# Optimization experiments

Hardware: AMD Instinct MI355X
Metric: run time of the kernel (lower is better)

Reference implementation:

```python
"""One inference step of a 2-layer hybrid diffusion / flow-matching backbone.

Layer pattern (interleaved, M = 2 token mixers, each widened with a SiLU gate
path Mamba-block style, so each layer is a single adaLN-modulated sub-layer):
  layer 0: Fourier token mixer (FNet-style real 2-D DFT over (positions, group channels),
           4 channel groups), gated, output projection
  layer 1: windowed grouped-query attention (+-128 tokens) with learned per-head sink
           logit, QK-norm, 2-D axial rotary on latent tokens, gated, output projection

Context (un-noised prefix, modulated by c_ctx) reads only context; latent tokens read
their latent neighbourhood plus all context keys in one softmax (attention layer);
the Fourier mixer treats context and latent as two separate sequences.

Inputs:
  x_prompt   (BATCH, SEQ, D_MODEL)              context tokens of new requests
  x_sample   (DEC_BATCH, DEC_SEQ, D_MODEL)      noisy latent tokens (grid, GRID_W wide)
  cache_k_l1 (DEC_BATCH, PAST_LEN, N_KV_HEADS, HEAD_DIM)  cached context keys, layer 1
  cache_v_l1 (DEC_BATCH, PAST_LEN, N_KV_HEADS, HEAD_DIM)  cached context values, layer 1
  c          (DEC_BATCH, D_MODEL)               conditioning vector of latent requests
  c_ctx      (D_MODEL,)                         learned conditioning vector for context
  + per-layer weights.
Output tuple:
  (y_prompt (BATCH, SEQ, D_MODEL),
   y_sample (DEC_BATCH, DEC_SEQ, D_MODEL),
   new_k_l1 (BATCH, SEQ, N_KV_HEADS, HEAD_DIM),
   new_v_l1 (BATCH, SEQ, N_KV_HEADS, HEAD_DIM))
"""
import jax, jax.numpy as jnp
from jax import lax

D_MODEL = 1024
BATCH = 16
SEQ = 256
DEPTH = 2
DEC_BATCH = 2
DEC_SEQ = 1024
PAST_LEN = 256

GRID_W = 64
N_MIXERS = 2
BRANCH_WIDTH = D_MODEL
N_FOURIER_GROUPS = 4
HEAD_DIM = 64
N_HEADS = BRANCH_WIDTH // HEAD_DIM
N_KV_HEADS = 4
GQA_GROUP = N_HEADS // N_KV_HEADS
KV_WIDTH = N_KV_HEADS * HEAD_DIM
WINDOW = 128
BLOCK = 128
ROPE_THETA = 10000.0
EPS = 1e-6
NEG_INF = -1e30


def rms_norm(x, w):
    xf = x.astype(jnp.float32)
    y = xf * lax.rsqrt(jnp.mean(xf * xf, axis=-1, keepdims=True) + EPS)
    return (y * w.astype(jnp.float32)).astype(x.dtype)


def modulation(cond, w_mod, b_mod):
    m = jax.nn.silu(cond) @ w_mod + b_mod
    shift, scale, gate = jnp.split(m[:, None, :], 3, axis=-1)
    return shift, scale, gate


def modulated_norm(x, cond, norm_w, w_mod, b_mod):
    shift, scale, gate = modulation(cond, w_mod, b_mod)
    return rms_norm(x, norm_w) * (1 + scale) + shift, gate


def fourier_mix(u):
    b, s, e = u.shape
    ug = u.astype(jnp.float32).reshape(b, s, N_FOURIER_GROUPS, e // N_FOURIER_GROUPS)
    f = jnp.fft.fft2(ug, axes=(1, 3), norm="ortho")
    return jnp.real(f).reshape(b, s, e).astype(u.dtype)


def fourier_layer(x, cond, norm_w, w_mod, b_mod, w_in, w_out):
    h, gate = modulated_norm(x, cond, norm_w, w_mod, b_mod)
    u, z = jnp.split(h @ w_in, 2, axis=-1)
    y = fourier_mix(u) * jax.nn.silu(z)
    return x + gate * (y @ w_out)


def attn_project(h, w_in, q_norm_w, k_norm_w):
    b, s, _ = h.shape
    q, k, v, z = jnp.split(h @ w_in, [BRANCH_WIDTH, BRANCH_WIDTH + KV_WIDTH,
                                      BRANCH_WIDTH + 2 * KV_WIDTH], axis=-1)
    q = rms_norm(q.reshape(b, s, N_KV_HEADS, GQA_GROUP, HEAD_DIM), q_norm_w)
    k = rms_norm(k.reshape(b, s, N_KV_HEADS, HEAD_DIM), k_norm_w)
    v = v.reshape(b, s, N_KV_HEADS, HEAD_DIM)
    return q, k, v, z


def axial_rope_tables(s):
    rows = s // GRID_W
    row = jnp.repeat(jnp.arange(rows, dtype=jnp.float32), GRID_W)
    col = jnp.tile(jnp.arange(GRID_W, dtype=jnp.float32), rows)
    n_freq = HEAD_DIM // 4
    inv = ROPE_THETA ** (-jnp.arange(n_freq, dtype=jnp.float32) / n_freq)
    ang = jnp.concatenate([row[:, None] * inv, col[:, None] * inv], axis=-1)
    return jnp.cos(ang), jnp.sin(ang)


def apply_rope(x, cos, sin):
    shp = (cos.shape[0],) + (1,) * (x.ndim - 3) + (cos.shape[1],)
    c, s_ = cos.reshape(shp), sin.reshape(shp)
    xf = x.astype(jnp.float32)
    x1, x2 = jnp.split(xf, 2, axis=-1)
    return jnp.concatenate([x1 * c - x2 * s_, x1 * s_ + x2 * c], axis=-1).astype(x.dtype)


def sink_softmax(scores, sink):
    s_col = jnp.broadcast_to(sink.astype(jnp.float32).reshape(N_KV_HEADS, GQA_GROUP, 1, 1),
                             scores.shape[:-1] + (1,))
    p = jax.nn.softmax(jnp.concatenate([scores, s_col], axis=-1), axis=-1)
    return p[..., :-1]


def context_attention(q, k, v, sink):
    b, s = q.shape[:2]
    nq = s // BLOCK
    scale = HEAD_DIM ** -0.5
    qb = jnp.moveaxis(q.reshape(b, nq, BLOCK, N_KV_HEADS, GQA_GROUP, HEAD_DIM), 1, 0)
    kf, vf = k.astype(jnp.float32), v.astype(jnp.float32)

    def one_block(qi):
        sc = jnp.einsum("bqkgd,bjkd->bkgqj", qi.astype(jnp.float32), kf) * scale
        p = sink_softmax(sc, sink)
        return jnp.einsum("bkgqj,bjkd->bqkgd", p, vf)

    o = lax.map(one_block, qb)
    return jnp.moveaxis(o, 0, 1).reshape(b, s, BRANCH_WIDTH).astype(q.dtype)


def latent_attention(q, k, v, k_ctx, v_ctx, sink):
    b, s = q.shape[:2]
    nb = s // BLOCK
    scale = HEAD_DIM ** -0.5
    pad = ((0, 0), (BLOCK, BLOCK), (0, 0), (0, 0))
    kp = jnp.pad(k.astype(jnp.float32), pad).reshape(b, nb + 2, BLOCK, N_KV_HEADS, HEAD_DIM)
    vp = jnp.pad(v.astype(jnp.float32), pad).reshape(b, nb + 2, BLOCK, N_KV_HEADS, HEAD_DIM)
    kb = jnp.concatenate([kp[:, :-2], kp[:, 1:-1], kp[:, 2:]], axis=2)
    vb = jnp.concatenate([vp[:, :-2], vp[:, 1:-1], vp[:, 2:]], axis=2)
    qb = q.astype(jnp.float32).reshape(b, nb, BLOCK, N_KV_HEADS, GQA_GROUP, HEAD_DIM)
    kc, vc = k_ctx.astype(jnp.float32), v_ctx.astype(jnp.float32)

    s_loc = jnp.einsum("bnqkgd,bnjkd->bnkgqj", qb, kb) * scale
    n_i = jnp.arange(nb)[:, None, None]
    q_i = jnp.arange(BLOCK)[None, :, None]
    k_j = jnp.arange(3 * BLOCK)[None, None, :]
    kpos = n_i * BLOCK + k_j - BLOCK
    qpos = n_i * BLOCK + q_i
    valid = (jnp.abs(kpos - qpos) <= WINDOW) & (kpos >= 0) & (kpos < s)
    s_loc = jnp.where(valid[None, :, None, None], s_loc, NEG_INF)
    s_ctx = jnp.einsum("bnqkgd,bjkd->bnkgqj", qb, kc) * scale

    p = sink_softmax(jnp.concatenate([s_loc, s_ctx], axis=-1), sink)
    p_loc, p_ctx = p[..., :3 * BLOCK], p[..., 3 * BLOCK:]
    o = (jnp.einsum("bnkgqj,bnjkd->bnqkgd", p_loc, vb)
         + jnp.einsum("bnkgqj,bjkd->bnqkgd", p_ctx, vc))
    return o.reshape(b, s, BRANCH_WIDTH).astype(q.dtype)


def attn_layer_context(x, cond, norm_w, w_mod, b_mod, w_in, q_norm_w, k_norm_w, sink, w_out):
    h, gate = modulated_norm(x, cond, norm_w, w_mod, b_mod)
    q, k, v, z = attn_project(h, w_in, q_norm_w, k_norm_w)
    o = context_attention(q, k, v, sink)
    return x + gate * ((o * jax.nn.silu(z)) @ w_out), k, v


def attn_layer_latent(x, cond, k_ctx, v_ctx, norm_w, w_mod, b_mod, w_in, q_norm_w, k_norm_w,
                      sink, w_out):
    h, gate = modulated_norm(x, cond, norm_w, w_mod, b_mod)
    q, k, v, z = attn_project(h, w_in, q_norm_w, k_norm_w)
    cos, sin = axial_rope_tables(x.shape[1])
    q, k = apply_rope(q, cos, sin), apply_rope(k, cos, sin)
    o = latent_attention(q, k, v, k_ctx, v_ctx, sink)
    return x + gate * ((o * jax.nn.silu(z)) @ w_out)


def setup_inputs(seed: int = 0) -> dict:
    key = jax.random.key(seed)
    ks = jax.random.split(key, 24)
    f32 = jnp.float32
    D, E = D_MODEL, BRANCH_WIDTH
    nrm = lambda k, shape, s: jax.random.normal(k, shape, f32) * s
    return {
        "x_prompt": nrm(ks[0], (BATCH, SEQ, D), 1.0),
        "x_sample": nrm(ks[1], (DEC_BATCH, DEC_SEQ, D), 1.0),
        "cache_k_l1": nrm(ks[2], (DEC_BATCH, PAST_LEN, N_KV_HEADS, HEAD_DIM), 1.0),
        "cache_v_l1": nrm(ks[3], (DEC_BATCH, PAST_LEN, N_KV_HEADS, HEAD_DIM), 1.0),
        "c": nrm(ks[4], (DEC_BATCH, D), 1.0),
        "c_ctx": nrm(ks[5], (D,), 1.0),
        "norm_w_l0": 1.0 + nrm(ks[6], (D,), 0.02),
        "w_mod_l0": nrm(ks[7], (D, 3 * D), 0.5 * D ** -0.5),
        "b_mod_l0": nrm(ks[8], (3 * D,), 0.02),
        "w_in_l0": nrm(ks[9], (D, 2 * E), D ** -0.5),
        "w_out_l0": nrm(ks[10], (E, D), E ** -0.5),
        "norm_w_l1": 1.0 + nrm(ks[11], (D,), 0.02),
        "w_mod_l1": nrm(ks[12], (D, 3 * D), 0.5 * D ** -0.5),
        "b_mod_l1": nrm(ks[13], (3 * D,), 0.02),
        "w_in_l1": nrm(ks[14], (D, 2 * E + 2 * KV_WIDTH), D ** -0.5),
        "q_norm_w_l1": 1.0 + nrm(ks[15], (HEAD_DIM,), 0.02),
        "k_norm_w_l1": 1.0 + nrm(ks[16], (HEAD_DIM,), 0.02),
        "sink_l1": nrm(ks[17], (N_HEADS,), 0.5),
        "w_out_l1": nrm(ks[18], (E, D), E ** -0.5),
    }


def reference(x_prompt, x_sample, cache_k_l1, cache_v_l1, c, c_ctx,
              norm_w_l0, w_mod_l0, b_mod_l0, w_in_l0, w_out_l0,
              norm_w_l1, w_mod_l1, b_mod_l1, w_in_l1, q_norm_w_l1, k_norm_w_l1, sink_l1,
              w_out_l1):
    fourier_params = (norm_w_l0, w_mod_l0, b_mod_l0, w_in_l0, w_out_l0)
    attn_params = (norm_w_l1, w_mod_l1, b_mod_l1, w_in_l1, q_norm_w_l1, k_norm_w_l1, sink_l1,
                   w_out_l1)
    layer_params = (fourier_params, attn_params)
    cond_ctx = c_ctx[None, :]
    xp, xs = x_prompt, x_sample
    new_k_l1, new_v_l1 = None, None
    for i in range(DEPTH):
        p = layer_params[i]
        if i % N_MIXERS == 0:
            xp = fourier_layer(xp, cond_ctx, *p)
            xs = fourier_layer(xs, c, *p)
        else:
            xp, new_k_l1, new_v_l1 = attn_layer_context(xp, cond_ctx, *p)
            xs = attn_layer_latent(xs, c, cache_k_l1, cache_v_l1, *p)
    return (xp, xs, new_k_l1, new_v_l1)
```

## Files before the change

### kernel.hip

```cpp
#include <hip/hip_runtime.h>
#include <hip/hip_cooperative_groups.h>
#include <stdint.h>
#include <cstdio>
namespace cg = cooperative_groups;

#ifndef SINGLE_LAUNCH
#define SINGLE_LAUNCH 1
#endif

typedef unsigned short bf16_t;
typedef short bf16x8 __attribute__((ext_vector_type(8)));
typedef float f32x16 __attribute__((ext_vector_type(16)));
typedef float f32x4 __attribute__((ext_vector_type(4)));
typedef unsigned u32x4 __attribute__((ext_vector_type(4)));
typedef unsigned u32x2 __attribute__((ext_vector_type(2)));
#define DEVI __device__ __forceinline__

constexpr int NTOK = 6144, NCTX = 4096, D = 1024;
constexpr float EPSV = 1e-6f;
constexpr float LOG2E = 1.4426950408889634f;

constexpr size_t WS_MOD = 0;
constexpr size_t WS_WT0IN = 1 << 20;
constexpr size_t WS_WT0OUT = WS_WT0IN + (size_t)2048 * 1024 * 2;
constexpr size_t WS_WT1IN = WS_WT0OUT + (size_t)1024 * 1024 * 2;
constexpr size_t WS_WT1OUT = WS_WT1IN + (size_t)2560 * 1024 * 2;
constexpr size_t WS_TW256 = WS_WT1OUT + (size_t)1024 * 1024 * 2;
constexpr size_t WS_TS256 = WS_TW256 + (size_t)512 * 256 * 2;
constexpr size_t WS_TS1024 = WS_TS256 + (size_t)256 * 512 * 2;
constexpr size_t WS_ROPEC = WS_TS1024 + (size_t)1024 * 2048 * 2;
constexpr size_t WS_ROPES = WS_ROPEC + (size_t)1024 * 32 * 4;
constexpr size_t WS_KC = WS_ROPES + (size_t)1024 * 32 * 4;
constexpr size_t WS_VCT = WS_KC + (size_t)2 * 256 * 256 * 2;
constexpr size_t WS_H = WS_VCT + (size_t)2 * 256 * 256 * 2;
constexpr size_t WS_U = WS_H + (size_t)NTOK * D * 2;
constexpr size_t WS_SZ = WS_U + (size_t)NTOK * D * 2;
constexpr size_t WS_VT = WS_SZ + (size_t)NTOK * D * 2;
constexpr size_t WS_Y = WS_VT + (size_t)NTOK * 2048 * 2;
constexpr size_t WS_X1 = WS_Y + (size_t)NTOK * D * 2;
constexpr size_t WS_Q = WS_X1 + (size_t)NTOK * D * 4;
constexpr size_t WS_KB = WS_Q + (size_t)NTOK * D * 2;
constexpr size_t WS_VTB = WS_KB + (size_t)NTOK * 256 * 2;
constexpr size_t WS_BAR = WS_VTB + (size_t)NTOK * 256 * 2;
constexpr size_t WS_CNT = WS_BAR + 14336;
constexpr size_t WS_ROWSS = WS_BAR + 16384;
constexpr size_t WS_BIAS1 = WS_ROWSS + 6144 * 4;
constexpr size_t WS_MODP = WS_BIAS1 + 3 * 2560 * 4;
constexpr size_t WS_END = WS_MODP + (size_t)4 * 18432 * 4;

struct Params {
    const float *x_prompt, *x_sample, *cache_k, *cache_v, *c, *c_ctx;
    const float *norm_w0, *w_mod0, *b_mod0, *w_in0, *w_out0;
    const float *norm_w1, *w_mod1, *b_mod1, *w_in1, *qnw, *knw, *sink, *w_out1;
    float* out;
    unsigned char* ws;
    long long ph_lo, ph_hi;
};

DEVI unsigned cvt_pk_bf16(float lo, float hi) { unsigned r; asm("v_cvt_pk_bf16_f32 %0, %1, %2" : "=v"(r) : "v"(lo), "v"(hi)); return r; }
DEVI bf16_t f2bf(float f) { return (bf16_t)(cvt_pk_bf16(f, 0.f) & 0xffffu); }
DEVI float silu_f(float v) { return v / (1.f + __expf(-v)); }
DEVI int swap23(int x) { return (x & ~12) | ((x & 4) << 1) | ((x & 8) >> 1); }
DEVI int cond_of(int m) { return m < NCTX ? 0 : 1 + ((m - NCTX) >> 10); }

DEVI void glds16(const void* g, void* l) { __builtin_amdgcn_global_load_lds(g, l, 16, 0, 0); }

template <class Epi>
DEVI void gemm_tile(const bf16_t* __restrict__ A, int lda, const bf16_t* __restrict__ B, int ldb, int nk,
                    unsigned char* lds, const Epi& epi, int m0, int n0) {
    const int tid = threadIdx.x, lane = tid & 63, wid = tid >> 6, wr = wid >> 1, wc = wid & 1;
    const int srow = tid >> 3;
    const int slc = (tid & 7) ^ ((tid >> 4) & 7);
    const bf16_t* gA = A + (size_t)(m0 + srow) * lda + slc * 8;
    const bf16_t* gB = B + (size_t)(n0 + srow) * ldb + slc * 8;
    const int fr = lane & 31, fh = lane >> 5, sw = (lane >> 1) & 7;
    const unsigned aoff = (wr * 64 + fr) * 128, boff = 16384 + (wc * 64 + fr) * 128;
    f32x16 acc[2][2];
#pragma unroll
    for (int i = 0; i < 2; ++i)
#pragma unroll
        for (int j = 0; j < 2; ++j)
#pragma unroll
            for (int r = 0; r < 16; ++r) acc[i][j][r] = 0.f;
    {
        unsigned char* la = lds + tid * 16;
#pragma unroll
        for (int i = 0; i < 4; ++i) {
            glds16(gA + (size_t)i * 32 * lda, la + i * 4096);
            glds16(gB + (size_t)i * 32 * ldb, la + 16384 + i * 4096);
        }
    }
    for (int kt = 0; kt < nk; ++kt) {
        asm volatile("s_waitcnt vmcnt(0)" ::: "memory");
        __syncthreads();
        if (kt + 1 < nk) {
            unsigned char* la = lds + ((kt + 1) & 1) * 32768 + tid * 16;
            const int ko = (kt + 1) * 64;
#pragma unroll
            for (int i = 0; i < 4; ++i) {
                glds16(gA + (size_t)i * 32 * lda + ko, la + i * 4096);
                glds16(gB + (size_t)i * 32 * ldb + ko, la + 16384 + i * 4096);
            }
        }
        const unsigned char* base = lds + (kt & 1) * 32768;
        bf16x8 af[4][2], bfr[4][2];
#define LDFRAG(ks) { const int ch = ((2 * (ks) + fh) ^ sw) * 16; \
            af[ks][0] = *(const bf16x8*)(base + aoff + ch); bfr[ks][0] = *(const bf16x8*)(base + boff + ch); \
            bfr[ks][1] = *(const bf16x8*)(base + boff + 4096 + ch); af[ks][1] = *(const bf16x8*)(base + aoff + 4096 + ch); }
#define MFMA4(ks) { acc[0][0] = __builtin_amdgcn_mfma_f32_32x32x16_bf16(bfr[ks][0], af[ks][0], acc[0][0], 0, 0, 0); \
            acc[0][1] = __builtin_amdgcn_mfma_f32_32x32x16_bf16(bfr[ks][1], af[ks][0], acc[0][1], 0, 0, 0); \
            acc[1][0] = __builtin_amdgcn_mfma_f32_32x32x16_bf16(bfr[ks][0], af[ks][1], acc[1][0], 0, 0, 0); \
            acc[1][1] = __builtin_amdgcn_mfma_f32_32x32x16_bf16(bfr[ks][1], af[ks][1], acc[1][1], 0, 0, 0); }
        LDFRAG(0) LDFRAG(1)
        __builtin_amdgcn_sched_barrier(0);
        MFMA4(0) LDFRAG(2)
        __builtin_amdgcn_sched_barrier(0);
        MFMA4(1) LDFRAG(3)
        __builtin_amdgcn_sched_barrier(0);
        MFMA4(2)
        __builtin_amdgcn_sched_barrier(0);
        MFMA4(3)
#undef LDFRAG
#undef MFMA4
    }
    epi(acc, m0 + wr * 64, n0 + wc * 64, fr, fh);
    __syncthreads();
}

DEVI int xcd_remap(int t, int T) { return (t & 7) * (T >> 3) + (t >> 3); }

DEVI void mod_item(const Params& p, int it, unsigned char* lds) {
    const int tid = threadIdx.x;
    const int ks = it & 3, lc = it >> 2, l = lc / 48, cc = lc % 48;
    float* sc = (float*)lds;
    for (int i = tid; i < 768; i += 256) {
        const int cv = i >> 8, k = ks * 256 + (i & 255);
        const float cval = cv == 0 ? p.c_ctx[k] : p.c[(cv - 1) * 1024 + k];
        sc[i] = silu_f(cval);
    }
    __syncthreads();
    const float* W = (l ? p.w_mod1 : p.w_mod0) + (size_t)ks * 256 * 3072;
    const int cg4 = tid & 15, rg = tid >> 4, c0 = cc * 64 + cg4 * 4;
    f32x4 w[16];
#pragma unroll
    for (int i = 0; i < 16; ++i) w[i] = *(const f32x4*)(W + (size_t)(rg + 16 * i) * 3072 + c0);
    f32x4 a0 = {0.f, 0.f, 0.f, 0.f}, a1 = a0, a2 = a0;
#pragma unroll
    for (int i = 0; i < 16; ++i) { const int k = rg + 16 * i; a0 += sc[k] * w[i]; a1 += sc[256 + k] * w[i]; a2 += sc[512 + k] * w[i]; }
    float* red = (float*)(lds + 12288);
#pragma unroll
    for (int e = 0; e < 4; ++e) {
        red[(rg * 3 + 0) * 64 + cg4 * 4 + e] = a0[e];
        red[(rg * 3 + 1) * 64 + cg4 * 4 + e] = a1[e];
        red[(rg * 3 + 2) * 64 + cg4 * 4 + e] = a2[e];
    }
    __syncthreads();
    if (tid < 192) {
        const int cv = tid >> 6, j = tid & 63;
        float s = 0.f;
#pragma unroll
        for (int r = 0; r < 16; ++r) s += red[(r * 3 + cv) * 64 + j];
        float* modp = (float*)(p.ws + WS_MODP) + (size_t)ks * 18432;
        __hip_atomic_store(&modp[(l * 3 + cv) * 3072 + cc * 64 + j], s, __ATOMIC_RELAXED, __HIP_MEMORY_SCOPE_AGENT);
    }
    asm volatile("s_waitcnt vmcnt(0)" ::: "memory");
    __syncthreads();
    if (tid == 0) __hip_atomic_fetch_add((unsigned*)(p.ws + WS_CNT), 1u, __ATOMIC_RELAXED, __HIP_MEMORY_SCOPE_AGENT);
}

DEVI void transpose_item(const Params& p, int idx, unsigned char* lds) {
    const int tid = threadIdx.x;
    const float* src; bf16_t* dst; int N;
    if (idx < 512) { src = p.w_in0; dst = (bf16_t*)(p.ws + WS_WT0IN); N = 2048; }
    else if (idx < 768) { idx -= 512; src = p.w_out0; dst = (bf16_t*)(p.ws + WS_WT0OUT); N = 1024; }
    else if (idx < 1408) { idx -= 768; src = p.w_in1; dst = (bf16_t*)(p.ws + WS_WT1IN); N = 2560; }
    else { idx -= 1408; src = p.w_out1; dst = (bf16_t*)(p.ws + WS_WT1OUT); N = 1024; }
    const int ntn = N >> 6;
    const int kt = idx / ntn, nt = idx % ntn;
    float* tl = (float*)lds;
#pragma unroll
    for (int pass = 0; pass < 4; ++pass) {
        const int r = pass * 16 + (tid >> 4), c4 = (tid & 15) * 4;
        const f32x4 v = *(const f32x4*)(src + (size_t)(kt * 64 + r) * N + nt * 64 + c4);
#pragma unroll
        for (int e = 0; e < 4; ++e) tl[r * 65 + c4 + e] = v[e];
    }
    __syncthreads();
#pragma unroll
    for (int pass = 0; pass < 2; ++pass) {
        const int n = pass * 32 + (tid >> 3), kc = tid & 7;
        float v[8];
#pragma unroll
        for (int j = 0; j < 8; ++j) v[j] = tl[(kc * 8 + j) * 65 + n];
        u32x4 w;
        w.x = cvt_pk_bf16(v[0], v[1]); w.y = cvt_pk_bf16(v[2], v[3]); w.z = cvt_pk_bf16(v[4], v[5]); w.w = cvt_pk_bf16(v[6], v[7]);
        *(u32x4*)(dst + (size_t)(nt * 64 + n) * 1024 + kt * 64 + kc * 8) = w;
    }
    __syncthreads();
}

DEVI void phase0(const Params& p, unsigned char* lds) {
    constexpr int NMOD = 384, NTR = 1664;
    for (int it = blockIdx.x; it < NMOD + NTR; it += gridDim.x) {
        if (it < NMOD) mod_item(p, it, lds); else transpose_item(p, it - NMOD, lds);
    }
    const int gt = blockIdx.x * 256 + threadIdx.x, gs = gridDim.x * 256;
    bf16_t* tw256 = (bf16_t*)(p.ws + WS_TW256);
    bf16_t* ts256 = (bf16_t*)(p.ws + WS_TS256);
    bf16_t* ts1024 = (bf16_t*)(p.ws + WS_TS1024);
    for (int i = gt; i < 512 * 256; i += gs) {
        const int m = i >> 8, j = i & 255, which = m >> 8, cp = m & 255;
        const int r = (cp * j) & 255;
        float s, c; sincospif((float)r * (1.f / 128.f), &s, &c);
        tw256[i] = f2bf(which ? s : c);
    }
    for (int i = gt; i < 256 * 512; i += gs) {
        const int sp = i >> 9, k2 = i & 511, which = k2 >> 8, s0 = k2 & 255;
        const int r = (sp * s0) & 255;
        float s, c; sincospif((float)r * (1.f / 128.f), &s, &c);
        ts256[i] = f2bf((which ? -s : c) * (1.f / 256.f));
    }
    for (int i = gt; i < 1024 * 2048; i += gs) {
        const int sp = i >> 11, k2 = i & 2047, which = k2 >> 10, s0 = k2 & 1023;
        const int r = (sp * s0) & 1023;
        float s, c; sincospif((float)r * (1.f / 512.f), &s, &c);
        ts1024[i] = f2bf((which ? -s : c) * (1.f / 512.f));
    }
    float* ropec = (float*)(p.ws + WS_ROPEC);
    float* ropes = (float*)(p.ws + WS_ROPES);
    for (int i = gt; i < 1024 * 32; i += gs) {
        const int pos = i >> 5, f = i & 31;
        const int row = pos >> 6, col = pos & 63;
        const float inv = powf(10000.f, -(float)(f & 15) * (1.f / 16.f));
        const float ang = (float)(f < 16 ? row : col) * inv;
        float s, c; sincosf(ang, &s, &c);
        ropec[i] = c; ropes[i] = s;
    }
    for (int i = gt; i < NTOK; i += gs) ((float*)(p.ws + WS_ROWSS))[i] = 0.f;
    bf16_t* kc = (bf16_t*)(p.ws + WS_KC);
    bf16_t* vct = (bf16_t*)(p.ws + WS_VCT);
    for (int i = gt; i < 2 * 256 * 256; i += gs) {
        kc[i] = f2bf(p.cache_k[i]);
        const int b = i >> 16, kvh = (i >> 14) & 3, d = (i >> 8) & 63, pp = i & 255;
        const int key = swap23(pp);
        vct[i] = f2bf(p.cache_v[((b * 256 + key) * 4 + kvh) * 64 + d]);
    }
}

DEVI void phase_norm(const Params& p, int layer, const float* lmod  ) {
    const int lane = threadIdx.x & 63, wid = threadIdx.x >> 6;
    const float* nw = layer ? p.norm_w1 : p.norm_w0;
    bf16_t* H = (bf16_t*)(p.ws + WS_H);
    for (int row = blockIdx.x * 4 + wid; row < NTOK; row += gridDim.x * 4) {
        const float* xr;
        if (layer == 0) xr = row < NCTX ? p.x_prompt + (size_t)row * D : p.x_sample + (size_t)(row - NCTX) * D;
        else xr = (const float*)(p.ws + WS_X1) + (size_t)row * D;
        const float* mv = lmod + cond_of(row) * 2048;
        f32x4 v[4];
        float ss = 0.f;
#pragma unroll
        for (int i = 0; i < 4; ++i) {
            v[i] = *(const f32x4*)(xr + i * 256 + lane * 4);
            ss += v[i][0] * v[i][0] + v[i][1] * v[i][1] + v[i][2] * v[i][2] + v[i][3] * v[i][3];
        }
#pragma unroll
        for (int o = 32; o >= 1; o >>= 1) ss += __shfl_xor(ss, o);
        const float rstd = rsqrtf(ss * (1.f / 1024.f) + EPSV);
#pragma unroll
        for (int i = 0; i < 4; ++i) {
            const int k = i * 256 + lane * 4;
            const f32x4 w = *(const f32x4*)(nw + k);
            const f32x4 sh = *(const f32x4*)(mv + k);
            const f32x4 scl = *(const f32x4*)(mv + 1024 + k);
            float h[4];
#pragma unroll
            for (int e = 0; e < 4; ++e) h[e] = (v[i][e] * rstd * w[e]) * (1.f + scl[e]) + sh[e];
            u32x2 o; o.x = cvt_pk_bf16(h[0], h[1]); o.y = cvt_pk_bf16(h[2], h[3]);
            *(u32x2*)(H + (size_t)row * D + k) = o;
        }
    }
}

DEVI void bias1_items(const Params& p) {
    const int lane = threadIdx.x & 63, gw = blockIdx.x * 4 + (threadIdx.x >> 6), nw = gridDim.x * 4;
    const float* mod1 = (const float*)(p.ws + WS_MOD) + 3 * 3072;
    const bf16_t* WT = (const bf16_t*)(p.ws + WS_WT1IN);
    float* bias1 = (float*)(p.ws + WS_BIAS1);
    for (int n = gw; n < 2560; n += nw) {
        float w[16];
        const u32x4 r0 = *(const u32x4*)(WT + (size_t)n * 1024 + lane * 16), r1 = *(const u32x4*)(WT + (size_t)n * 1024 + lane * 16 + 8);
        const unsigned rr[8] = {r0.x, r0.y, r0.z, r0.w, r1.x, r1.y, r1.z, r1.w};
#pragma unroll
        for (int i = 0; i < 8; ++i) { w[2 * i] = __uint_as_float(rr[i] << 16); w[2 * i + 1] = __uint_as_float(rr[i] & 0xffff0000u); }
        float s[3];
#pragma unroll
        for (int cv = 0; cv < 3; ++cv) {
            float a = 0.f;
#pragma unroll
            for (int q = 0; q < 4; ++q) {
                const f32x4 sh = *(const f32x4*)(mod1 + cv * 3072 + lane * 16 + q * 4);
#pragma unroll
                for (int e = 0; e < 4; ++e) a += sh[e] * w[q * 4 + e];
            }
#pragma unroll
            for (int o = 32; o >= 1; o >>= 1) a += __shfl_xor(a, o);
            s[cv] = a;
        }
        if (lane == 0) { bias1[n] = s[0]; bias1[2560 + n] = s[1]; bias1[5120 + n] = s[2]; }
    }
}

struct EpiInL0 {
    bf16_t *U, *SZ;
    DEVI void operator()(const f32x16 (&acc)[2][2], int mbase, int nbase, int fr, int fh) const {
        const bool isz = nbase >= 1024;
        bf16_t* dst = isz ? SZ : U;
        const int nb0 = isz ? nbase - 1024 : nbase;
#pragma unroll
        for (int mb = 0; mb < 2; ++mb)
#pragma unroll
            for (int nb = 0; nb < 2; ++nb)
#pragma unroll
                for (int g = 0; g < 4; ++g) {
                    const int m = mbase + mb * 32 + fr, n = nb0 + nb * 32 + 8 * g + 4 * fh;
                    float v[4];
#pragma unroll
                    for (int e = 0; e < 4; ++e) { v[e] = acc[mb][nb][4 * g + e]; if (isz) v[e] = silu_f(v[e]); }
                    u32x2 o; o.x = cvt_pk_bf16(v[0], v[1]); o.y = cvt_pk_bf16(v[2], v[3]);
                    *(u32x2*)(dst + (size_t)m * D + n) = o;
                }
    }
};

struct EpiChanDft {
    bf16_t* VT; int g;
    DEVI void operator()(const f32x16 (&acc)[2][2], int mbase, int nbase, int fr, int fh) const {
        int S, bgi, s0; bf16_t* base;
        if (nbase < NCTX) { S = 256; bgi = (nbase >> 8) * 4 + g; s0 = nbase & 255; base = VT; }
        else { const int t = nbase - NCTX; S = 1024; bgi = (t >> 10) * 4 + g; s0 = t & 1023; base = VT + (size_t)64 * 256 * 512; }
#pragma unroll
        for (int mb = 0; mb < 2; ++mb)
#pragma unroll
            for (int nb = 0; nb < 2; ++nb)
#pragma unroll
                for (int gq = 0; gq < 4; ++gq) {
                    const int m = mbase + mb * 32 + fr, which = m >> 8, cp = m & 255;
                    const int s = s0 + nb * 32 + 8 * gq + 4 * fh;
                    u32x2 o; o.x = cvt_pk_bf16(acc[mb][nb][4 * gq], acc[mb][nb][4 * gq + 1]); o.y = cvt_pk_bf16(acc[mb][nb][4 * gq + 2], acc[mb][nb][4 * gq + 3]);
                    *(u32x2*)(base + ((size_t)bgi * 256 + cp) * (2 * S) + which * S + s) = o;
                }
    }
};

struct EpiSeqDft {
    const bf16_t* SZ; bf16_t* Y; int tok0, g;
    DEVI void operator()(const f32x16 (&acc)[2][2], int mbase, int nbase, int fr, int fh) const {
#pragma unroll
        for (int mb = 0; mb < 2; ++mb)
#pragma unroll
            for (int nb = 0; nb < 2; ++nb)
#pragma unroll
                for (int gq = 0; gq < 4; ++gq) {
                    const int tok = tok0 + mbase + mb * 32 + fr;
                    const int col = g * 256 + nbase + nb * 32 + 8 * gq + 4 * fh;
                    const u32x2 z = *(const u32x2*)(SZ + (size_t)tok * D + col);
                    const float z0 = __uint_as_float(z.x << 16), z1 = __uint_as_float(z.x & 0xffff0000u);
                    const float z2 = __uint_as_float(z.y << 16), z3 = __uint_as_float(z.y & 0xffff0000u);
                    u32x2 o; o.x = cvt_pk_bf16(acc[mb][nb][4 * gq] * z0, acc[mb][nb][4 * gq + 1] * z1);
                    o.y = cvt_pk_bf16(acc[mb][nb][4 * gq + 2] * z2, acc[mb][nb][4 * gq + 3] * z3);
                    *(u32x2*)(Y + (size_t)tok * D + col) = o;
                }
    }
};

template <bool NEXT> struct EpiOut {
    const float* xa; const float* xb;
    const float* mod;
    float* out;
    const float* nw1; const float* mod1; bf16_t* Hn; float* rowss;
    DEVI void operator()(const f32x16 (&acc)[2][2], int mbase, int nbase, int fr, int fh) const {
        const int cv = cond_of(mbase);
        const float* gate = mod + cv * 3072 + 2048;
#pragma unroll
        for (int mb = 0; mb < 2; ++mb) {
            const int m = mbase + mb * 32 + fr;
            const float* xr = m < NCTX ? xa + (size_t)m * D : xb + (size_t)(m - NCTX) * D;
            float ss = 0.f;
#pragma unroll
            for (int nb = 0; nb < 2; ++nb)
#pragma unroll
                for (int g = 0; g < 4; ++g) {
                    const int n = nbase + nb * 32 + 8 * g + 4 * fh;
                    const f32x4 xv = *(const f32x4*)(xr + n);
                    const f32x4 gv = *(const f32x4*)(gate + n);
                    f32x4 o;
#pragma unroll
                    for (int e = 0; e < 4; ++e) o[e] = xv[e] + gv[e] * acc[mb][nb][4 * g + e];
                    *(f32x4*)(out + (size_t)m * D + n) = o;
                    if (NEXT) {
                        const f32x4 w = *(const f32x4*)(nw1 + n);
                        const f32x4 sc = *(const f32x4*)(mod1 + cv * 3072 + 1024 + n);
                        float h[4];
#pragma unroll
                        for (int e = 0; e < 4; ++e) { ss += o[e] * o[e]; h[e] = o[e] * w[e] * (1.f + sc[e]); }
                        u32x2 hb; hb.x = cvt_pk_bf16(h[0], h[1]); hb.y = cvt_pk_bf16(h[2], h[3]);
                        *(u32x2*)(Hn + (size_t)m * D + n) = hb;
                    }
                }
            if (NEXT) {
                ss += __shfl_xor(ss, 32);
                if (fh == 0) atomicAdd(rowss + m, ss);
            }
        }
    }
};

struct EpiInL1 {
    const float *qnw, *knw, *ropec, *ropes;
    bf16_t *Q, *KB, *VTB, *SZ;
    float *outk, *outv;
    const float* rowss; const float* bias1;
    DEVI void operator()(const f32x16 (&acc_in)[2][2], int mbase, int nbase, int fr, int fh) const {
        const bool lat = mbase >= NCTX;
        f32x16 acc[2][2];
        {
            const float* bp = bias1 + cond_of(mbase) * 2560 + nbase;
#pragma unroll
            for (int mb = 0; mb < 2; ++mb) {
                const float rstd = rsqrtf(rowss[mbase + mb * 32 + fr] * (1.f / 1024.f) + EPSV);
#pragma unroll
                for (int nb = 0; nb < 2; ++nb)
#pragma unroll
                    for (int g = 0; g < 4; ++g) {
                        const f32x4 bv = *(const f32x4*)(bp + nb * 32 + 8 * g + 4 * fh);
#pragma unroll
                        for (int e = 0; e < 4; ++e) acc[mb][nb][4 * g + e] = acc_in[mb][nb][4 * g + e] * rstd + bv[e];
                    }
            }
        }
        if (nbase < 1280) {
            const bool isq = nbase < 1024;
            const float* nwp = isq ? qnw : knw;
#pragma unroll
            for (int mb = 0; mb < 2; ++mb) {
                const int m = mbase + mb * 32 + fr;
                float ss = 0.f;
#pragma unroll
                for (int nb = 0; nb < 2; ++nb)
#pragma unroll
                    for (int r = 0; r < 16; ++r) ss += acc[mb][nb][r] * acc[mb][nb][r];
                ss += __shfl_xor(ss, 32);
                const float rn = rsqrtf(ss * (1.f / 64.f) + EPSV);
                const int pos = lat ? ((m - NCTX) & 1023) : 0;
#pragma unroll
                for (int g = 0; g < 4; ++g) {
                    const int d0 = 8 * g + 4 * fh;
                    const f32x4 w1 = *(const f32x4*)(nwp + d0), w2 = *(const f32x4*)(nwp + 32 + d0);
                    float x1[4], x2[4];
#pragma unroll
                    for (int e = 0; e < 4; ++e) { x1[e] = acc[mb][0][4 * g + e] * rn * w1[e]; x2[e] = acc[mb][1][4 * g + e] * rn * w2[e]; }
                    if (lat) {
                        const f32x4 cv = *(const f32x4*)(ropec + pos * 32 + d0), sv = *(const f32x4*)(ropes + pos * 32 + d0);
#pragma unroll
                        for (int e = 0; e < 4; ++e) { const float a = x1[e], b = x2[e]; x1[e] = a * cv[e] - b * sv[e]; x2[e] = a * sv[e] + b * cv[e]; }
                    }
                    if (isq) {
                        const float qs = 0.125f * LOG2E;
// ... 221 lines not shown
        __builtin_amdgcn_s_waitcnt(0);
        unsigned nloc = b.st[0], nx = b.st[1];
        if (nloc == 0u) { xcd_barrier_complete(bar, b.x, nloc, nx); b.st[0] = nloc; b.st[1] = nx; }
        const unsigned old = xb_add(&bar[XB_XSUB(b.x)], 1u);
        const unsigned gen = old / nloc;
        if (old + 1u == (gen + 1u) * nloc) {
            __builtin_amdgcn_fence(__ATOMIC_RELEASE, "agent");
            asm volatile("s_waitcnt vmcnt(0)" ::: "memory");
            const unsigned og = xb_add(&bar[XB_TOP], 1u);
            const unsigned tg = og / nx;
            if (og + 1u == (tg + 1u) * nx) xb_add(&bar[XB_TOPGEN], 1u);
            else XB_SPIN(xb_ld(&bar[XB_TOPGEN]) == tg, bar);
            __builtin_amdgcn_fence(__ATOMIC_ACQUIRE, "agent");
            xb_add(&bar[XB_XGEN(b.x)], 1u);
            asm volatile("s_waitcnt vmcnt(0)" ::: "memory");
        } else {
            XB_SPIN(xb_ld(&bar[XB_XGEN(b.x)]) == gen, bar);
            __builtin_amdgcn_fence(__ATOMIC_ACQUIRE, "agent");
            asm volatile("s_waitcnt vmcnt(0)" ::: "memory");
        }
    }
    __syncthreads();
}

DEVI void run_phase(const Params& p, int ph, unsigned char* lds) {
    const int G = gridDim.x;
    bf16_t* H = (bf16_t*)(p.ws + WS_H);
    bf16_t* U = (bf16_t*)(p.ws + WS_U);
    bf16_t* SZ = (bf16_t*)(p.ws + WS_SZ);
    bf16_t* VT = (bf16_t*)(p.ws + WS_VT);
    bf16_t* Y = (bf16_t*)(p.ws + WS_Y);
    float* X1 = (float*)(p.ws + WS_X1);
    const float* mod = (const float*)(p.ws + WS_MOD);
    switch (ph) {
    case 0: {
        phase0(p, lds);
        if (threadIdx.x == 0) {
            unsigned* cnt = (unsigned*)(p.ws + WS_CNT); unsigned sp = 0;
            while (__hip_atomic_load(cnt, __ATOMIC_RELAXED, __HIP_MEMORY_SCOPE_AGENT) < 384u) { __builtin_amdgcn_s_sleep(4); if (++sp > (1u << 22)) break; }
        }
        __syncthreads();
        const float* modp = (const float*)(p.ws + WS_MODP);
        if (blockIdx.x < 72) {
            const int i = blockIdx.x * 256 + threadIdx.x, l = i / 9216, j = i % 3072;
            float s = (l ? p.b_mod1 : p.b_mod0)[j];
#pragma unroll
            for (int ks = 0; ks < 4; ++ks) s += __hip_atomic_load(modp + ks * 18432 + i, __ATOMIC_RELAXED, __HIP_MEMORY_SCOPE_AGENT);
            ((float*)(p.ws + WS_MOD))[i] = s;
        }
        float* lmod = (float*)lds;
        {
            float tmp[24];
#pragma unroll
            for (int q = 0; q < 24; ++q) {
                const int i = threadIdx.x + 256 * q, src_i = (i >> 11) * 3072 + (i & 2047);
                float s = p.b_mod0[i & 2047];
#pragma unroll
                for (int ks = 0; ks < 4; ++ks) s += __hip_atomic_load(modp + ks * 18432 + src_i, __ATOMIC_RELAXED, __HIP_MEMORY_SCOPE_AGENT);
                tmp[q] = s;
            }
#pragma unroll
            for (int q = 0; q < 24; ++q) lmod[threadIdx.x + 256 * q] = tmp[q];
        }
        __syncthreads();
        phase_norm(p, 0, lmod);
    } break;
    case 2: {
        EpiInL0 e{U, SZ};
        for (int t = blockIdx.x; t < 768; t += G) {
            const int tt = xcd_remap(t, 768);
            gemm_tile(H, D, (const bf16_t*)(p.ws + WS_WT0IN), D, 16, lds, e, (tt >> 4) * 128, (tt & 15) * 128);
        }
    } break;
    case 3: {
        bias1_items(p);
        for (int t = blockIdx.x; t < 768; t += G) {
            const int tt = xcd_remap(t, 768);
            const int mt = tt & 3, g = (tt >> 2) & 3, nt = tt >> 4;
            EpiChanDft e{VT, g};
            gemm_tile((const bf16_t*)(p.ws + WS_TW256), 256, U + g * 256, D, 4, lds, e, mt * 128, nt * 128);
        }
    } break;
    case 4: {
        for (int t = blockIdx.x; t < 384; t += G) {
            if (t < 128) {
                const int nt = t & 1, mt = (t >> 1) & 7, bg = t >> 4;
                EpiSeqDft e{SZ, Y, NCTX + (bg >> 2) * 1024, bg & 3};
                gemm_tile((const bf16_t*)(p.ws + WS_TS1024), 2048, VT + (size_t)64 * 256 * 512 + (size_t)bg * 256 * 2048, 2048, 32, lds, e, mt * 128, nt * 128);
            } else {
                const int u = t - 128, nt = u & 1, mt = (u >> 1) & 1, bg = u >> 2;
                EpiSeqDft e{SZ, Y, (bg >> 2) * 256, bg & 3};
                gemm_tile((const bf16_t*)(p.ws + WS_TS256), 512, VT + (size_t)bg * 256 * 512, 512, 8, lds, e, mt * 128, nt * 128);
            }
        }
    } break;
    case 5: {
        EpiOut<true> e{p.x_prompt, p.x_sample, mod, X1, p.norm_w1, mod + 3 * 3072, H, (float*)(p.ws + WS_ROWSS)};
        for (int t = blockIdx.x; t < 384; t += G) {
            const int tt = xcd_remap(t, 384);
            gemm_tile(Y, D, (const bf16_t*)(p.ws + WS_WT0OUT), D, 16, lds, e, (tt >> 3) * 128, (tt & 7) * 128);
        }
    } break;
    case 7: {
        EpiInL1 e{p.qnw, p.knw, (const float*)(p.ws + WS_ROPEC), (const float*)(p.ws + WS_ROPES),
                  (bf16_t*)(p.ws + WS_Q), (bf16_t*)(p.ws + WS_KB), (bf16_t*)(p.ws + WS_VTB), SZ,
                  p.out + (size_t)NTOK * D, p.out + (size_t)NTOK * D + (size_t)NCTX * 256,
                  (const float*)(p.ws + WS_ROWSS), (const float*)(p.ws + WS_BIAS1)};
        for (int t = blockIdx.x; t < 960; t += G) {
            const int tt = xcd_remap(t, 960);
            gemm_tile(H, D, (const bf16_t*)(p.ws + WS_WT1IN), D, 16, lds, e, (tt / 20) * 128, (tt % 20) * 128);
        }
    } break;
    case 8: {
        for (int t = blockIdx.x; t < 768; t += G) attn_item(p, t, lds);
    } break;
    case 9: {
        EpiOut<false> e{X1, X1 + (size_t)NCTX * D, mod + 3 * 3072, p.out, nullptr, nullptr, nullptr, nullptr};
        for (int t = blockIdx.x; t < 384; t += G) {
            const int tt = xcd_remap(t, 384);
            gemm_tile(Y, D, (const bf16_t*)(p.ws + WS_WT1OUT), D, 16, lds, e, (tt >> 3) * 128, (tt & 7) * 128);
        }
    } break;
    }
}

__global__ void __launch_bounds__(256, 2) mega(Params p) {
    __shared__ __attribute__((aligned(16))) unsigned char lds[65536 + 16];
    cg::grid_group grid = cg::this_grid();
#if SINGLE_LAUNCH
    volatile LAS unsigned* st = (volatile LAS unsigned*)(lds + 65536);
    if (threadIdx.x < 4) st[threadIdx.x] = 0u;
    __syncthreads();
    XcdBarrier bar = xcd_barrier_post((unsigned*)(p.ws + WS_BAR), st);
    if (p.ph_hi == 777) grid.sync();
#ifndef REP_PH
#define REP_PH -1
#endif
#ifndef REP_SY
#define REP_SY 0
#endif
#define PH(n) run_phase(p, n, lds); if (REP_PH == n) run_phase(p, n, lds);
#define SY() xcd_barrier(bar); if (REP_SY) xcd_barrier(bar);
#else
    const int lo = (int)p.ph_lo, hi = (int)p.ph_hi;
#define PH(n) if (lo <= n && n < hi) run_phase(p, n, lds);
#define SY()
#endif
    PH(0) SY() PH(2) SY() PH(3) SY() PH(4) SY() PH(5) SY() PH(7) SY() PH(8) SY() PH(9)
}

extern "C" void kernel_launch(void* const* d_in, const int* in_sizes, int n_in, void* d_out, int out_size, void* d_ws, size_t ws_size, hipStream_t stream) {
    static int grid_blocks = 0;
    if (!grid_blocks) {
        int dev = 0, cus = 0, per_cu = 0;
        hipGetDevice(&dev);
        hipDeviceGetAttribute(&cus, hipDeviceAttributeMultiprocessorCount, dev);
        hipOccupancyMaxActiveBlocksPerMultiprocessor(&per_cu, mega, 256, 0);
        if (per_cu > 2) per_cu = 2;
        if (per_cu < 1) per_cu = 1;
        grid_blocks = cus * per_cu;
    }
    Params p{};
    const float* const* in = (const float* const*)d_in;
    p.x_prompt = in[0]; p.x_sample = in[1]; p.cache_k = in[2]; p.cache_v = in[3]; p.c = in[4]; p.c_ctx = in[5];
    p.norm_w0 = in[6]; p.w_mod0 = in[7]; p.b_mod0 = in[8]; p.w_in0 = in[9]; p.w_out0 = in[10];
    p.norm_w1 = in[11]; p.w_mod1 = in[12]; p.b_mod1 = in[13]; p.w_in1 = in[14]; p.qnw = in[15]; p.knw = in[16]; p.sink = in[17]; p.w_out1 = in[18];
    p.out = (float*)d_out; p.ws = (unsigned char*)d_ws;
#if SINGLE_LAUNCH
    p.ph_lo = 0; p.ph_hi = 10;
    hipMemsetAsync((unsigned char*)d_ws + WS_BAR, 0, 16384, stream);
    void* args[] = {&p};
    hipError_t e = hipLaunchCooperativeKernel((void*)mega, dim3(grid_blocks), dim3(256), args, 0, stream);
    if (e != hipSuccess) fprintf(stderr, "cooperative launch failed: %s (grid %d)\n", hipGetErrorString(e), grid_blocks);
#else
    for (int ph = 0; ph < 10; ++ph) {
        p.ph_lo = ph; p.ph_hi = ph + 1;
        hipLaunchKernelGGL(mega, dim3(grid_blocks), dim3(256), 0, stream, p);
    }
#endif
}
```

Before: 327.3 us.

## Balance phase work across 512 blocks with half-height GEMM tiles and LUT twiddles

Adds a 64-row (MB=1) variant of the GEMM tile and uses it to split the latent part of the sequence DFT and the output projections, so 384-tile phases map evenly onto a 512-block grid instead of leaving a ragged second wave. Attention items are statically assigned so the latter half of the blocks take two items each. Phase 0 now software-pipelines the weight transpose loads across items and replaces per-element sincospif with an LDS cosine lookup table, and silu uses a fast reciprocal. This costs more code paths keyed on G==512, and the smaller tiles give less operand reuse per block.

Measured after the change: 321.0 us. About the same (-1.9%).

```diff
diff --git a/kernel.hip b/kernel.hip
--- a/kernel.hip
+++ b/kernel.hip
@@ -59,13 +59,13 @@
 
 DEVI unsigned cvt_pk_bf16(float lo, float hi) { unsigned r; asm("v_cvt_pk_bf16_f32 %0, %1, %2" : "=v"(r) : "v"(lo), "v"(hi)); return r; }
 DEVI bf16_t f2bf(float f) { return (bf16_t)(cvt_pk_bf16(f, 0.f) & 0xffffu); }
-DEVI float silu_f(float v) { return v / (1.f + __expf(-v)); }
+DEVI float silu_f(float v) { return v * __builtin_amdgcn_rcpf(1.f + __expf(-v)); }
 DEVI int swap23(int x) { return (x & ~12) | ((x & 4) << 1) | ((x & 8) >> 1); }
 DEVI int cond_of(int m) { return m < NCTX ? 0 : 1 + ((m - NCTX) >> 10); }
 
 DEVI void glds16(const void* g, void* l) { __builtin_amdgcn_global_load_lds(g, l, 16, 0, 0); }
 
-template <class Epi>
+template <int MB = 2, class Epi>
 DEVI void gemm_tile(const bf16_t* __restrict__ A, int lda, const bf16_t* __restrict__ B, int ldb, int nk,
                     unsigned char* lds, const Epi& epi, int m0, int n0) {
     const int tid = threadIdx.x, lane = tid & 63, wid = tid >> 6, wr = wid >> 1, wc = wid & 1;
@@ -74,10 +74,10 @@
     const bf16_t* gA = A + (size_t)(m0 + srow) * lda + slc * 8;
     const bf16_t* gB = B + (size_t)(n0 + srow) * ldb + slc * 8;
     const int fr = lane & 31, fh = lane >> 5, sw = (lane >> 1) & 7;
-    const unsigned aoff = (wr * 64 + fr) * 128, boff = 16384 + (wc * 64 + fr) * 128;
-    f32x16 acc[2][2];
-#pragma unroll
-    for (int i = 0; i < 2; ++i)
+    const unsigned aoff = (wr * 32 * MB + fr) * 128, boff = 16384 + (wc * 64 + fr) * 128;
+    f32x16 acc[MB][2];
+#pragma unroll
+    for (int i = 0; i < MB; ++i)
 #pragma unroll
         for (int j = 0; j < 2; ++j)
 #pragma unroll
@@ -86,7 +86,7 @@
         unsigned char* la = lds + tid * 16;
 #pragma unroll
         for (int i = 0; i < 4; ++i) {
-            glds16(gA + (size_t)i * 32 * lda, la + i * 4096);
+            if (i < 2 * MB) glds16(gA + (size_t)i * 32 * lda, la + i * 4096);
             glds16(gB + (size_t)i * 32 * ldb, la + 16384 + i * 4096);
         }
     }
@@ -98,7 +98,7 @@
             const int ko = (kt + 1) * 64;
 #pragma unroll
             for (int i = 0; i < 4; ++i) {
-                glds16(gA + (size_t)i * 32 * lda + ko, la + i * 4096);
+                if (i < 2 * MB) glds16(gA + (size_t)i * 32 * lda + ko, la + i * 4096);
                 glds16(gB + (size_t)i * 32 * ldb + ko, la + 16384 + i * 4096);
             }
         }
@@ -106,11 +106,11 @@
         bf16x8 af[4][2], bfr[4][2];
 #define LDFRAG(ks) { const int ch = ((2 * (ks) + fh) ^ sw) * 16; \
             af[ks][0] = *(const bf16x8*)(base + aoff + ch); bfr[ks][0] = *(const bf16x8*)(base + boff + ch); \
-            bfr[ks][1] = *(const bf16x8*)(base + boff + 4096 + ch); af[ks][1] = *(const bf16x8*)(base + aoff + 4096 + ch); }
+            bfr[ks][1] = *(const bf16x8*)(base + boff + 4096 + ch); if (MB == 2) af[ks][1] = *(const bf16x8*)(base + aoff + 4096 + ch); }
 #define MFMA4(ks) { acc[0][0] = __builtin_amdgcn_mfma_f32_32x32x16_bf16(bfr[ks][0], af[ks][0], acc[0][0], 0, 0, 0); \
             acc[0][1] = __builtin_amdgcn_mfma_f32_32x32x16_bf16(bfr[ks][1], af[ks][0], acc[0][1], 0, 0, 0); \
-            acc[1][0] = __builtin_amdgcn_mfma_f32_32x32x16_bf16(bfr[ks][0], af[ks][1], acc[1][0], 0, 0, 0); \
-            acc[1][1] = __builtin_amdgcn_mfma_f32_32x32x16_bf16(bfr[ks][1], af[ks][1], acc[1][1], 0, 0, 0); }
+            if (MB == 2) { acc[MB - 1][0] = __builtin_amdgcn_mfma_f32_32x32x16_bf16(bfr[ks][0], af[ks][1], acc[MB - 1][0], 0, 0, 0); \
+            acc[MB - 1][1] = __builtin_amdgcn_mfma_f32_32x32x16_bf16(bfr[ks][1], af[ks][1], acc[MB - 1][1], 0, 0, 0); } }
         LDFRAG(0) LDFRAG(1)
         __builtin_amdgcn_sched_barrier(0);
         MFMA4(0) LDFRAG(2)
@@ -123,7 +123,7 @@
 #undef LDFRAG
 #undef MFMA4
     }
-    epi(acc, m0 + wr * 64, n0 + wc * 64, fr, fh);
+    epi(acc, m0 + wr * 32 * MB, n0 + wc * 64, fr, fh);
     __syncthreads();
 }
 
@@ -168,63 +168,78 @@
     if (tid == 0) __hip_atomic_fetch_add((unsigned*)(p.ws + WS_CNT), 1u, __ATOMIC_RELAXED, __HIP_MEMORY_SCOPE_AGENT);
 }
 
-DEVI void transpose_item(const Params& p, int idx, unsigned char* lds) {
+struct TrDesc { const float* src; bf16_t* dst; int N, kt, nt; };
+DEVI TrDesc tr_desc(const Params& p, int idx) {
+    TrDesc d;
+    if (idx < 512) { d.src = p.w_in0; d.dst = (bf16_t*)(p.ws + WS_WT0IN); d.N = 2048; }
+    else if (idx < 768) { idx -= 512; d.src = p.w_out0; d.dst = (bf16_t*)(p.ws + WS_WT0OUT); d.N = 1024; }
+    else if (idx < 1408) { idx -= 768; d.src = p.w_in1; d.dst = (bf16_t*)(p.ws + WS_WT1IN); d.N = 2560; }
+    else { idx -= 1408; d.src = p.w_out1; d.dst = (bf16_t*)(p.ws + WS_WT1OUT); d.N = 1024; }
+    const int ntn = d.N >> 6;
+    d.kt = idx / ntn; d.nt = idx % ntn;
+    return d;
+}
+DEVI void transpose_items(const Params& p, int first, int end, int stride, unsigned char* lds) {
     const int tid = threadIdx.x;
-    const float* src; bf16_t* dst; int N;
-    if (idx < 512) { src = p.w_in0; dst = (bf16_t*)(p.ws + WS_WT0IN); N = 2048; }
-    else if (idx < 768) { idx -= 512; src = p.w_out0; dst = (bf16_t*)(p.ws + WS_WT0OUT); N = 1024; }
-    else if (idx < 1408) { idx -= 768; src = p.w_in1; dst = (bf16_t*)(p.ws + WS_WT1IN); N = 2560; }
-    else { idx -= 1408; src = p.w_out1; dst = (bf16_t*)(p.ws + WS_WT1OUT); N = 1024; }
-    const int ntn = N >> 6;
-    const int kt = idx / ntn, nt = idx % ntn;
     float* tl = (float*)lds;
-#pragma unroll
-    for (int pass = 0; pass < 4; ++pass) {
-        const int r = pass * 16 + (tid >> 4), c4 = (tid & 15) * 4;
-        const f32x4 v = *(const f32x4*)(src + (size_t)(kt * 64 + r) * N + nt * 64 + c4);
-#pragma unroll
-        for (int e = 0; e < 4; ++e) tl[r * 65 + c4 + e] = v[e];
-    }
-    __syncthreads();
-#pragma unroll
-    for (int pass = 0; pass < 2; ++pass) {
-        const int n = pass * 32 + (tid >> 3), kc = tid & 7;
-        float v[8];
-#pragma unroll
-        for (int j = 0; j < 8; ++j) v[j] = tl[(kc * 8 + j) * 65 + n];
-        u32x4 w;
-        w.x = cvt_pk_bf16(v[0], v[1]); w.y = cvt_pk_bf16(v[2], v[3]); w.z = cvt_pk_bf16(v[4], v[5]); w.w = cvt_pk_bf16(v[6], v[7]);
-        *(u32x4*)(dst + (size_t)(nt * 64 + n) * 1024 + kt * 64 + kc * 8) = w;
-    }
-    __syncthreads();
+    if (first >= end) return;
+    f32x4 v[4];
+    TrDesc d = tr_desc(p, first);
+#pragma unroll
+    for (int pass = 0; pass < 4; ++pass) v[pass] = *(const f32x4*)(d.src + (size_t)(d.kt * 64 + pass * 16 + (tid >> 4)) * d.N + d.nt * 64 + (tid & 15) * 4);
+    for (int idx = first; idx < end; idx += stride) {
+#pragma unroll
+        for (int pass = 0; pass < 4; ++pass) {
+            const int r = pass * 16 + (tid >> 4), c4 = (tid & 15) * 4;
+#pragma unroll
+            for (int e = 0; e < 4; ++e) tl[r * 65 + c4 + e] = v[pass][e];
+        }
+        const TrDesc cur = d;
+        if (idx + stride < end) {
+            d = tr_desc(p, idx + stride);
+#pragma unroll
+            for (int pass = 0; pass < 4; ++pass) v[pass] = *(const f32x4*)(d.src + (size_t)(d.kt * 64 + pass * 16 + (tid >> 4)) * d.N + d.nt * 64 + (tid & 15) * 4);
+        }
+        __syncthreads();
+#pragma unroll
+        for (int pass = 0; pass < 2; ++pass) {
+            const int n = pass * 32 + (tid >> 3), kc = tid & 7;
+            float x[8];
+#pragma unroll
+            for (int j = 0; j < 8; ++j) x[j] = tl[(kc * 8 + j) * 65 + n];
+            u32x4 w;
+            w.x = cvt_pk_bf16(x[0], x[1]); w.y = cvt_pk_bf16(x[2], x[3]); w.z = cvt_pk_bf16(x[4], x[5]); w.w = cvt_pk_bf16(x[6], x[7]);
+            *(u32x4*)(cur.dst + (size_t)(cur.nt * 64 + n) * 1024 + cur.kt * 64 + kc * 8) = w;
+        }
+        __syncthreads();
+    }
 }
 
 DEVI void phase0(const Params& p, unsigned char* lds) {
-    constexpr int NMOD = 384, NTR = 1664;
-    for (int it = blockIdx.x; it < NMOD + NTR; it += gridDim.x) {
-        if (it < NMOD) mod_item(p, it, lds); else transpose_item(p, it - NMOD, lds);
-    }
+    for (int it = blockIdx.x; it < 384; it += gridDim.x) mod_item(p, it, lds);
+    transpose_items(p, (blockIdx.x + 128) % gridDim.x, 1664, gridDim.x, lds);
     const int gt = blockIdx.x * 256 + threadIdx.x, gs = gridDim.x * 256;
     bf16_t* tw256 = (bf16_t*)(p.ws + WS_TW256);
     bf16_t* ts256 = (bf16_t*)(p.ws + WS_TS256);
     bf16_t* ts1024 = (bf16_t*)(p.ws + WS_TS1024);
+    float* lut = (float*)(lds + 32768);
+    __syncthreads();
+    for (int r = threadIdx.x; r < 1024; r += 256) lut[r] = cospif((float)r * (1.f / 512.f));
+    __syncthreads();
     for (int i = gt; i < 512 * 256; i += gs) {
         const int m = i >> 8, j = i & 255, which = m >> 8, cp = m & 255;
-        const int r = (cp * j) & 255;
-        float s, c; sincospif((float)r * (1.f / 128.f), &s, &c);
-        tw256[i] = f2bf(which ? s : c);
+        const int r = ((cp * j) & 255) << 2;
+        tw256[i] = f2bf(which ? lut[(r - 256) & 1023] : lut[r]);
     }
     for (int i = gt; i < 256 * 512; i += gs) {
         const int sp = i >> 9, k2 = i & 511, which = k2 >> 8, s0 = k2 & 255;
-        const int r = (sp * s0) & 255;
-        float s, c; sincospif((float)r * (1.f / 128.f), &s, &c);
-        ts256[i] = f2bf((which ? -s : c) * (1.f / 256.f));
+        const int r = ((sp * s0) & 255) << 2;
+        ts256[i] = f2bf((which ? -lut[(r - 256) & 1023] : lut[r]) * (1.f / 256.f));
     }
     for (int i = gt; i < 1024 * 2048; i += gs) {
         const int sp = i >> 11, k2 = i & 2047, which = k2 >> 10, s0 = k2 & 1023;
         const int r = (sp * s0) & 1023;
-        float s, c; sincospif((float)r * (1.f / 512.f), &s, &c);
-        ts1024[i] = f2bf((which ? -s : c) * (1.f / 512.f));
+        ts1024[i] = f2bf((which ? -lut[(r - 256) & 1023] : lut[r]) * (1.f / 512.f));
     }
     float* ropec = (float*)(p.ws + WS_ROPEC);
     float* ropes = (float*)(p.ws + WS_ROPES);
@@ -352,11 +367,11 @@
     }
 };
 
-struct EpiSeqDft {
+template <int MB> struct EpiSeqDft {
     const bf16_t* SZ; bf16_t* Y; int tok0, g;
-    DEVI void operator()(const f32x16 (&acc)[2][2], int mbase, int nbase, int fr, int fh) const {
-#pragma unroll
-        for (int mb = 0; mb < 2; ++mb)
+    DEVI void operator()(const f32x16 (&acc)[MB][2], int mbase, int nbase, int fr, int fh) const {
+#pragma unroll
+        for (int mb = 0; mb < MB; ++mb)
 #pragma unroll
             for (int nb = 0; nb < 2; ++nb)
 #pragma unroll
@@ -373,16 +388,16 @@
     }
 };
 
-template <bool NEXT> struct EpiOut {
+template <bool NEXT, int MB> struct EpiOut {
     const float* xa; const float* xb;
     const float* mod;
     float* out;
     const float* nw1; const float* mod1; bf16_t* Hn; float* rowss;
-    DEVI void operator()(const f32x16 (&acc)[2][2], int mbase, int nbase, int fr, int fh) const {
+    DEVI void operator()(const f32x16 (&acc)[MB][2], int mbase, int nbase, int fr, int fh) const {
         const int cv = cond_of(mbase);
         const float* gate = mod + cv * 3072 + 2048;
 #pragma unroll
-        for (int mb = 0; mb < 2; ++mb) {
+        for (int mb = 0; mb < MB; ++mb) {
             const int m = mbase + mb * 32 + fr;
             const float* xr = m < NCTX ? xa + (size_t)m * D : xb + (size_t)(m - NCTX) * D;
             float ss = 0.f;
@@ -770,20 +785,25 @@
         }
     } break;
     case 4: {
-        for (int t = blockIdx.x; t < 384; t += G) {
-            if (t < 128) {
-                const int nt = t & 1, mt = (t >> 1) & 7, bg = t >> 4;
-                EpiSeqDft e{SZ, Y, NCTX + (bg >> 2) * 1024, bg & 3};
-                gemm_tile((const bf16_t*)(p.ws + WS_TS1024), 2048, VT + (size_t)64 * 256 * 512 + (size_t)bg * 256 * 2048, 2048, 32, lds, e, mt * 128, nt * 128);
+        for (int t = blockIdx.x; t < 512; t += G) {
+            if (t < 256) {
+                const int nt = t & 1, mt = (t >> 1) & 15, bg = t >> 5;
+                EpiSeqDft<1> e{SZ, Y, NCTX + (bg >> 2) * 1024, bg & 3};
+                gemm_tile<1>((const bf16_t*)(p.ws + WS_TS1024), 2048, VT + (size_t)64 * 256 * 512 + (size_t)bg * 256 * 2048, 2048, 32, lds, e, mt * 64, nt * 128);
             } else {
-                const int u = t - 128, nt = u & 1, mt = (u >> 1) & 1, bg = u >> 2;
-                EpiSeqDft e{SZ, Y, (bg >> 2) * 256, bg & 3};
-                gemm_tile((const bf16_t*)(p.ws + WS_TS256), 512, VT + (size_t)bg * 256 * 512, 512, 8, lds, e, mt * 128, nt * 128);
+                const int u = t - 256, nt = u & 1, mt = (u >> 1) & 1, bg = u >> 2;
+                EpiSeqDft<2> e{SZ, Y, (bg >> 2) * 256, bg & 3};
+                gemm_tile<2>((const bf16_t*)(p.ws + WS_TS256), 512, VT + (size_t)bg * 256 * 512, 512, 8, lds, e, mt * 128, nt * 128);
             }
         }
     } break;
     case 5: {
-        EpiOut<true> e{p.x_prompt, p.x_sample, mod, X1, p.norm_w1, mod + 3 * 3072, H, (float*)(p.ws + WS_ROWSS)};
+        EpiOut<true, 2> e{p.x_prompt, p.x_sample, mod, X1, p.norm_w1, mod + 3 * 3072, H, (float*)(p.ws + WS_ROWSS)};
+        EpiOut<true, 1> e1{p.x_prompt, p.x_sample, mod, X1, p.norm_w1, mod + 3 * 3072, H, (float*)(p.ws + WS_ROWSS)};
+        if (G == 512) {
+            if (blockIdx.x < 256) { const int tt = xcd_remap(blockIdx.x, 256); gemm_tile<2>(Y, D, (const bf16_t*)(p.ws + WS_WT0OUT), D, 16, lds, e, (tt >> 3) * 128, (tt & 7) * 128); }
+            else { const int tt = xcd_remap(blockIdx.x - 256, 256); gemm_tile<1>(Y, D, (const bf16_t*)(p.ws + WS_WT0OUT), D, 16, lds, e1, 4096 + (tt >> 3) * 64, (tt & 7) * 128); }
+        } else
         for (int t = blockIdx.x; t < 384; t += G) {
             const int tt = xcd_remap(t, 384);
             gemm_tile(Y, D, (const bf16_t*)(p.ws + WS_WT0OUT), D, 16, lds, e, (tt >> 3) * 128, (tt & 7) * 128);
@@ -800,10 +820,19 @@
         }
     } break;
     case 8: {
-        for (int t = blockIdx.x; t < 768; t += G) attn_item(p, t, lds);
+        if (G == 512) {
+            if (blockIdx.x < 256) attn_item(p, blockIdx.x, lds);
+            else { attn_item(p, 256 + 2 * (blockIdx.x - 256), lds); attn_item(p, 257 + 2 * (blockIdx.x - 256), lds); }
+        } else
+            for (int t = blockIdx.x; t < 768; t += G) attn_item(p, t, lds);
     } break;
     case 9: {
-        EpiOut<false> e{X1, X1 + (size_t)NCTX * D, mod + 3 * 3072, p.out, nullptr, nullptr, nullptr, nullptr};
+        EpiOut<false, 2> e{X1, X1 + (size_t)NCTX * D, mod + 3 * 3072, p.out, nullptr, nullptr, nullptr, nullptr};
+        EpiOut<false, 1> e1{X1, X1 + (size_t)NCTX * D, mod + 3 * 3072, p.out, nullptr, nullptr, nullptr, nullptr};
+        if (G == 512) {
+            if (blockIdx.x < 256) { const int tt = xcd_remap(blockIdx.x, 256); gemm_tile<2>(Y, D, (const bf16_t*)(p.ws + WS_WT1OUT), D, 16, lds, e, (tt >> 3) * 128, (tt & 7) * 128); }
+            else { const int tt = xcd_remap(blockIdx.x - 256, 256); gemm_tile<1>(Y, D, (const bf16_t*)(p.ws + WS_WT1OUT), D, 16, lds, e1, 4096 + (tt >> 3) * 64, (tt & 7) * 128); }
+        } else
         for (int t = blockIdx.x; t < 384; t += G) {
             const int tt = xcd_remap(t, 384);
             gemm_tile(Y, D, (const bf16_t*)(p.ws + WS_WT1OUT), D, 16, lds, e, (tt >> 3) * 128, (tt & 7) * 128);
```
